# Kernel optimization log

Hardware: AMD Instinct MI355X
Metric: run time of the kernel (lower is better)

## Reference

```python
import math
import jax
import jax.numpy as jnp
from jax import lax

D_MODEL = 1024
BATCH = 8
SEQ = 4096
DEPTH = 4

EPS = 1e-6
POOL_WINDOWS = (2, 4, 8, 16)
POOL_GROUP = D_MODEL // 8
POOL_WIDTH = len(POOL_WINDOWS) * POOL_GROUP
DIL_PAIRS = ((128, 1), (512, 4), (2048, 16))
DIL_HEADS_PER_GROUP = 4
DIL_HEADS = len(DIL_PAIRS) * DIL_HEADS_PER_GROUP
DIL_HEAD_DIM = 64
DIL_QKV_WIDTH = DIL_HEADS * DIL_HEAD_DIM
DIL_OUT_WIDTH = DIL_HEADS_PER_GROUP * DIL_HEAD_DIM
REL_BUCKETS = 32
REL_MAX_DIST = 2048
SB_HEADS = 4
SB_HEAD_DIM = 128
SB_WIDTH = SB_HEADS * SB_HEAD_DIM
SB_BLOCK = 128
S5_WIDTH = D_MODEL // 2
S5_CH = 16
S5_GROUPS = S5_WIDTH // S5_CH
S5_STATE = 64
FFN_HIDDEN = ((8 * D_MODEL + 3 * 256 - 1) // (3 * 256)) * 256
N_BRANCHES = 4
IN_WIDTH = POOL_WIDTH + 3 * DIL_QKV_WIDTH + 3 * SB_WIDTH + S5_WIDTH
BRANCH_WIDTHS = (POOL_WIDTH, DIL_OUT_WIDTH, SB_WIDTH, S5_WIDTH)
BRANCH_WIDTH = sum(BRANCH_WIDTHS)


def rmsnorm(x, g):
    xf = x.astype(jnp.float32)
    y = xf * lax.rsqrt(jnp.mean(xf * xf, axis=-1, keepdims=True) + EPS)
    return (y * g.astype(jnp.float32)).astype(x.dtype)


def pool_mixer(u, w_grp, scale):
    B_, S_, _ = u.shape
    uf = u.astype(jnp.float32)
    cs = jnp.concatenate([jnp.zeros_like(uf[:, :1]), jnp.cumsum(uf, axis=1)], axis=1)
    t = jnp.arange(S_)
    outs = []
    for gi, w in enumerate(POOL_WINDOWS):
        sl = slice(gi * POOL_GROUP, (gi + 1) * POOL_GROUP)
        lo = jnp.maximum(t + 1 - w, 0)
        cnt = (t + 1 - lo).astype(jnp.float32)
        mean = (cs[:, 1:, sl] - cs[:, lo, sl]) / cnt[None, :, None]
        outs.append(mean - uf[:, :, sl])
    p = jnp.stack(outs, axis=2)
    y = jnp.einsum('bsgc,gcd->bsgd', p, w_grp.astype(jnp.float32)).reshape(B_, S_, POOL_WIDTH)
    return (y * scale.astype(jnp.float32)).astype(u.dtype)


def t5_bucket(dist):
    exact = REL_BUCKETS // 2
    df = jnp.maximum(dist, 1).astype(jnp.float32)
    large = exact + (jnp.log(df / exact) / math.log(REL_MAX_DIST / exact)
                     * (REL_BUCKETS - exact)).astype(jnp.int32)
    large = jnp.minimum(large, REL_BUCKETS - 1)
    return jnp.where(dist < exact, dist, large)


def dilated_group(q, k, v, bias_tab, window, dil):
    B_, S_, H, E = q.shape
    band = window // dil
    L = S_ // dil
    nb = -(-L // band)
    Lp = nb * band

    def to_sub(a):
        a = a.reshape(B_, L, dil, H, E).transpose(0, 2, 3, 1, 4)
        return jnp.pad(a, ((0, 0), (0, 0), (0, 0), (0, Lp - L), (0, 0)))

    def band_keys(a):
        a = jnp.pad(a, ((0, 0), (0, 0), (0, 0), (band, 0), (0, 0))).reshape(B_, dil, H, nb + 1, band, E)
        return jnp.concatenate([a[:, :, :, :-1], a[:, :, :, 1:]], axis=4)

    qb = to_sub(q).reshape(B_, dil, H, nb, band, E)
    kb = band_keys(to_sub(k))
    vb = band_keys(to_sub(v))
    i = jnp.arange(band)[:, None]
    c = jnp.arange(2 * band)[None, :]
    dist_sub = band + i - c
    in_band = (dist_sub >= 0) & (dist_sub <= band)
    n = jnp.arange(nb)[:, None, None]
    mask = in_band[None] & ((n > 0) | (c[None] >= band))
    buckets = t5_bucket(jnp.clip(dist_sub, 0, band) * dil)
    bias = bias_tab.astype(jnp.float32)[buckets].transpose(2, 0, 1)
    s = jnp.einsum('bdhnqe,bdhnke->bdhnqk', qb, kb, preferred_element_type=jnp.float32) / math.sqrt(E)
    s = jnp.where(mask[None, None, None], s + bias[None, None, :, None], -1e30)
    m = jnp.max(s, axis=-1, keepdims=True)
    p = jnp.exp(s - m)
    den = jnp.sum(p, axis=-1, keepdims=True)
    o = jnp.einsum('bdhnqk,bdhnke->bdhnqe', p, vb.astype(jnp.float32)) / den
    lse = (m + jnp.log(den))[..., 0]
    o = o.reshape(B_, dil, H, Lp, E)[:, :, :, :L].transpose(0, 3, 1, 2, 4).reshape(B_, S_, H, E)
    lse = lse.reshape(B_, dil, H, Lp)[:, :, :, :L].transpose(0, 3, 1, 2).reshape(B_, S_, H)
    return o, lse


def dilated_attention(qkv, rel_bias):
    B_, S_ = qkv.shape[:2]
    outs, lses = [], []
    for g, (window, dil) in enumerate(DIL_PAIRS):
        hs = slice(g * DIL_HEADS_PER_GROUP, (g + 1) * DIL_HEADS_PER_GROUP)
        o, lse = dilated_group(qkv[:, :, 0, hs], qkv[:, :, 1, hs], qkv[:, :, 2, hs],
                               rel_bias[:, hs], window, dil)
        outs.append(o)
        lses.append(lse)
    o = jnp.stack(outs, axis=0)
    alpha = jax.nn.softmax(jnp.stack(lses, axis=0), axis=0)
    y = jnp.sum(alpha[..., None] * o, axis=0)
    return y.reshape(B_, S_, DIL_OUT_WIDTH).astype(qkv.dtype)


def stick_breaking_attention(qkv):
    B_, S_, _, H, E = qkv.shape
    nb = S_ // SB_BLOCK
    qh = qkv[:, :, 0].transpose(0, 2, 1, 3)
    kh = qkv[:, :, 1].transpose(0, 2, 1, 3)
    vh = qkv[:, :, 2].transpose(0, 2, 1, 3).astype(jnp.float32)
    qblk = qh.reshape(B_, H, nb, SB_BLOCK, E).transpose(2, 0, 1, 3, 4)
    key_pos = jnp.arange(S_)

    def one_block(args):
        qb, bi = args
        z = jnp.einsum('bhqe,bhke->bhqk', qb, kh, preferred_element_type=jnp.float32) / math.sqrt(E)
        q_pos = bi * SB_BLOCK + jnp.arange(SB_BLOCK)
        mask = key_pos[None, :] < q_pos[:, None]
        log_not = jnp.where(mask, jax.nn.log_sigmoid(-z), 0.0)
        excl = lax.cumsum(log_not, axis=3, reverse=True) - log_not
        w = jnp.where(mask, jnp.exp(jax.nn.log_sigmoid(z) + excl), 0.0)
        return jnp.einsum('bhqk,bhke->bhqe', w, vh)

    o = lax.map(one_block, (qblk, jnp.arange(nb)))
    return o.transpose(1, 0, 3, 2, 4).reshape(B_, S_, SB_WIDTH).astype(qkv.dtype)


def s5_mixer(u, a_re, a_im, log_dt, b_re, b_im, c_re, c_im, d_skip, w_glu):
    B_, S_, _ = u.shape
    f32 = jnp.float32
    uf = u.astype(f32).reshape(B_, S_, S5_GROUPS, S5_CH)
    lam = lax.complex(a_re.astype(f32), a_im.astype(f32))
    dt = jnp.exp(log_dt.astype(f32))[:, None]
    lam_bar = jnp.exp(lam * dt)
    b_t = lax.complex(b_re.astype(f32), b_im.astype(f32))
    b_bar = ((lam_bar - 1.0) / lam)[:, :, None] * b_t
    bu = jnp.einsum('gpc,bsgc->bsgp', b_bar, uf.astype(jnp.complex64))
    a = jnp.broadcast_to(lam_bar, (1, S_) + lam_bar.shape)

    def combine(left, right):
        a_l, b_l = left
        a_r, b_r = right
        return a_r * a_l, a_r * b_l + b_r

    _, h = lax.associative_scan(combine, (a, bu), axis=1)
    c_t = lax.complex(c_re.astype(f32), c_im.astype(f32))
    y = jnp.real(jnp.einsum('gcp,bsgp->bsgc', c_t, h)) + d_skip.astype(f32).reshape(S5_GROUPS, S5_CH) * uf
    y = jax.nn.gelu(y.reshape(B_, S_, S5_WIDTH))
    gl = y @ w_glu.astype(f32)
    y = gl[..., :S5_WIDTH] * jax.nn.sigmoid(gl[..., S5_WIDTH:])
    return y.astype(u.dtype)


def setup_inputs(seed: int = 0) -> dict:
    key = jax.random.key(seed)
    ks = jax.random.split(key, 22)
    nrm = jax.random.normal
    f32 = jnp.float32
    x = nrm(ks[0], (BATCH, SEQ, D_MODEL), f32)
    attn_norm_g = 1.0 + 0.02 * nrm(ks[1], (DEPTH, D_MODEL), f32)
    w_in = nrm(ks[2], (DEPTH, D_MODEL, IN_WIDTH), f32) * D_MODEL ** -0.5
    pool_w = nrm(ks[3], (DEPTH, len(POOL_WINDOWS), POOL_GROUP, POOL_GROUP), f32) * POOL_GROUP ** -0.5
    pool_scale = 1.0 + 0.02 * nrm(ks[4], (DEPTH, POOL_WIDTH), f32)
    rel_bias = 0.5 * nrm(ks[5], (REL_BUCKETS, DIL_HEADS), f32)
    s5_a_re = -0.5 + 0.01 * nrm(ks[6], (DEPTH, S5_GROUPS, S5_STATE), f32)
    s5_a_im = jnp.pi * jnp.arange(S5_STATE, dtype=f32)[None, None, :] + 0.01 * nrm(ks[7], (DEPTH, S5_GROUPS, S5_STATE), f32)
    s5_log_dt = jax.random.uniform(ks[8], (DEPTH, S5_GROUPS), f32, minval=math.log(1e-3), maxval=math.log(1e-1))
    s5_b_re = nrm(ks[9], (DEPTH, S5_GROUPS, S5_STATE, S5_CH), f32) * (2 * S5_CH) ** -0.5
    s5_b_im = nrm(ks[10], (DEPTH, S5_GROUPS, S5_STATE, S5_CH), f32) * (2 * S5_CH) ** -0.5
    s5_c_re = nrm(ks[11], (DEPTH, S5_GROUPS, S5_CH, S5_STATE), f32) * S5_STATE ** -0.5
    s5_c_im = nrm(ks[12], (DEPTH, S5_GROUPS, S5_CH, S5_STATE), f32) * S5_STATE ** -0.5
    s5_d = nrm(ks[13], (DEPTH, S5_WIDTH), f32)
    s5_w_glu = nrm(ks[14], (DEPTH, S5_WIDTH, 2 * S5_WIDTH), f32) * S5_WIDTH ** -0.5
    row_scale = jnp.concatenate([jnp.full((w,), w ** -0.5, f32) for w in BRANCH_WIDTHS])
    w_branch = nrm(ks[15], (DEPTH, BRANCH_WIDTH, D_MODEL), f32) * row_scale[None, :, None]
    w_gate = nrm(ks[16], (DEPTH, N_BRANCHES, D_MODEL, D_MODEL), f32) * D_MODEL ** -0.5
    w_out = nrm(ks[17], (DEPTH, D_MODEL, D_MODEL), f32) * D_MODEL ** -0.5
    ffn_norm_g = 1.0 + 0.02 * nrm(ks[18], (DEPTH, D_MODEL), f32)
    w_up = nrm(ks[19], (DEPTH, D_MODEL, 2 * FFN_HIDDEN), f32) * D_MODEL ** -0.5
    w_down = nrm(ks[20], (DEPTH, FFN_HIDDEN, D_MODEL), f32) * FFN_HIDDEN ** -0.5
    final_norm_g = 1.0 + 0.02 * nrm(ks[21], (D_MODEL,), f32)
    return {'x': x, 'attn_norm_g': attn_norm_g, 'w_in': w_in, 'pool_w': pool_w,
            'pool_scale': pool_scale, 'rel_bias': rel_bias, 's5_a_re': s5_a_re,
            's5_a_im': s5_a_im, 's5_log_dt': s5_log_dt, 's5_b_re': s5_b_re, 's5_b_im': s5_b_im,
            's5_c_re': s5_c_re, 's5_c_im': s5_c_im, 's5_d': s5_d, 's5_w_glu': s5_w_glu,
            'w_branch': w_branch, 'w_gate': w_gate, 'w_out': w_out, 'ffn_norm_g': ffn_norm_g,
            'w_up': w_up, 'w_down': w_down, 'final_norm_g': final_norm_g}


def reference(x, attn_norm_g, w_in, pool_w, pool_scale, rel_bias, s5_a_re, s5_a_im, s5_log_dt,
              s5_b_re, s5_b_im, s5_c_re, s5_c_im, s5_d, s5_w_glu, w_branch, w_gate, w_out,
              ffn_norm_g, w_up, w_down, final_norm_g):
    B_, S_, _ = x.shape
    o1 = POOL_WIDTH
    o2 = o1 + 3 * DIL_QKV_WIDTH
# ... rest of the reference not shown
```

## Files before the change

kernel.hip:

```cpp
#include <hip/hip_runtime.h>
#include <hip/hip_bf16.h>
#include <hip/hip_cooperative_groups.h>
#include <cstdio>
namespace cg = cooperative_groups;

#ifndef ONE_LAUNCH
#define ONE_LAUNCH 1
#endif

typedef unsigned short u16;
using bf16x8 = __attribute__((ext_vector_type(8))) short;
using s16x4  = __attribute__((ext_vector_type(4))) short;
using f32x4  = __attribute__((ext_vector_type(4))) float;
using f32x16 = __attribute__((ext_vector_type(16))) float;
using u32x4  = __attribute__((ext_vector_type(4))) unsigned;
typedef __bf16 bf2_t __attribute__((ext_vector_type(2)));
typedef float f2_t __attribute__((ext_vector_type(2)));
#define DI __device__ __forceinline__
#define LAS __attribute__((address_space(3)))

constexpr int DM = 1024, BATCH = 8, SEQ = 4096, TOK = BATCH * SEQ, DEPTH = 4;
constexpr int INW = 4864, O1 = 512, O2 = 2816, O3 = 4352;
constexpr int FFN = 2816;
constexpr int NTHR = 512;
constexpr int LDS_BYTES = 147456;
constexpr int PH_PER_LAYER = 9, N_PHASES = DEPTH * PH_PER_LAYER + 1;

constexpr size_t WS_PROJ = 0;
constexpr size_t WS_XN   = WS_PROJ + (size_t)TOK * INW * 2;
constexpr size_t WS_PB   = WS_XN + (size_t)TOK * DM * 2;
constexpr size_t WS_MG   = WS_PB + (size_t)TOK * 512 * 2;
constexpr size_t WS_LSE  = WS_MG + (size_t)TOK * DM * 2;
constexpr size_t WS_WIN  = WS_LSE + (size_t)TOK * 12 * 4;
constexpr size_t WS_WG   = WS_WIN + (size_t)INW * DM * 2;
constexpr size_t WS_WB   = WS_WG + (size_t)4 * DM * DM * 2;
constexpr size_t WS_WO   = WS_WB + (size_t)DM * 1792 * 2;
constexpr size_t WS_WUP  = WS_WO + (size_t)DM * DM * 2;
constexpr size_t WS_WDN  = WS_WUP + (size_t)2 * FFN * DM * 2;
constexpr size_t WS_WGLU = WS_WDN + (size_t)DM * FFN * 2;
constexpr size_t WS_BAR  = WS_WGLU + (size_t)DM * 512 * 2;
constexpr size_t WS_END  = WS_BAR + 16384;

struct Params {
  const float* in[22];
  float* out;
  char* ws;
  int ph_lo, ph_hi;
};
typedef const Params __attribute__((address_space(4)))* CP;

DI unsigned pack2(float a, float b) { f2_t v = {a, b}; bf2_t r = __builtin_convertvector(v, bf2_t); return __builtin_bit_cast(unsigned, r); }
DI u16 f2bf(float a) { return (u16)(pack2(a, 0.f) & 0xffffu); }
DI float bf2f(u16 v) { return __uint_as_float(((unsigned)v) << 16); }
DI float bflo(unsigned v) { return __uint_as_float(v << 16); }
DI float bfhi(unsigned v) { return __uint_as_float(v & 0xffff0000u); }
DI void store4bf(u16* p, f32x4 a) { uint2 v; v.x = pack2(a[0], a[1]); v.y = pack2(a[2], a[3]); *(uint2*)p = v; }
DI f32x4 load4bf(const u16* p) { uint2 v = *(const uint2*)p; f32x4 r = {bflo(v.x), bfhi(v.x), bflo(v.y), bfhi(v.y)}; return r; }
DI float fexp2(float x) { return __builtin_amdgcn_exp2f(x); }
DI float flog2(float x) { return __builtin_amdgcn_logf(x); }
DI float frcp(float x) { return __builtin_amdgcn_rcpf(x); }
DI float sigmoidf_(float x) { return frcp(1.f + fexp2(-1.44269504089f * x)); }
DI float siluf_(float x) { return x * sigmoidf_(x); }
DI float gelu_tanh(float x) {
  float u = 0.7978845608028654f * (x + 0.044715f * x * x * x);
// ... 166 lines not shown
struct EpiResid { const float* xin; float* xout; int n0, n1;
  DI void operator()(f32x4& a0, f32x4& a1, int rl, int col, int, int) const {
    f32x4 v0 = *(const f32x4*)(xin + (long)col * DM + n0 + rl), v1 = *(const f32x4*)(xin + (long)col * DM + n1 + rl);
    *(f32x4*)(xout + (long)col * DM + n0 + rl) = v0 + a0; *(f32x4*)(xout + (long)col * DM + n1 + rl) = v1 + a1; } };
DI u16* stash_ptr(u16* base, int ld, int bc0, int j, int tid) { const int L = j * NTHR + tid; return base + (long)(bc0 + (L >> 5)) * ld + (L & 31) * 8; }
DI void unpack8(const u32x4& v, f32x4& lo, f32x4& hi) { lo = f32x4{bflo(v[0]), bfhi(v[0]), bflo(v[1]), bfhi(v[1])}; hi = f32x4{bflo(v[2]), bfhi(v[2]), bflo(v[3]), bfhi(v[3])}; }
struct EpiSig { u16* dst; int ld; int bc0;
  DI void operator()(f32x4& a0, f32x4& a1, int, int, int j, int tid) const {
    f32x4 r0, r1;
    for (int q = 0; q < 4; ++q) { r0[q] = fmaxf(sigmoidf_(a0[q]), 1e-20f); r1[q] = fmaxf(sigmoidf_(a1[q]), 1e-20f); }
    u32x4 v = {pack2(r0[0], r0[1]), pack2(r0[2], r0[3]), pack2(r1[0], r1[1]), pack2(r1[2], r1[3])};
    *(u32x4*)stash_ptr(dst, ld, bc0, j, tid) = v; } };
struct EpiRescale { u16* sc; int ldc; u16* sn; int ldn; int bc0;
  DI void operator()(f32x4& a0, f32x4& a1, int, int, int j, int tid) const {
    const u32x4 vc = *(const u32x4*)stash_ptr(sc, ldc, bc0, j, tid), vn = *(const u32x4*)stash_ptr(sn, ldn, bc0, j, tid);
    f32x4 c0, c1, n0, n1; unpack8(vc, c0, c1); unpack8(vn, n0, n1);
    for (int q = 0; q < 4; ++q) { a0[q] *= c0[q] * frcp(n0[q]); a1[q] *= c1[q] * frcp(n1[q]); } } };
struct EpiFinalGate { static constexpr int NC = 256; u16* mg; int nbase; int bc0;
  DI void tr(const f32x4& a0, const f32x4& a1, int, int, int j, int tid, f32x4& r0, f32x4& r1) const {
    const u32x4 vc = *(const u32x4*)stash_ptr(mg + nbase, DM, bc0, j, tid);
    f32x4 c0, c1; unpack8(vc, c0, c1); r0 = a0 * c0; r1 = a1 * c1; }
  DI u16* out(int row, int ch) const { return mg + (long)row * DM + nbase + ch * 8; } };

DI void phase_rmsnorm(WVP const float* __restrict__ x, const float* __restrict__ g, u16* __restrict__ o) {
  const int BID = get_bid(), GRD = get_grid();
  const int tid = get_tid(WV), wave = wave_of(tid), lane = tid & 63;
  f32x4 gv[4];
  for (int i = 0; i < 4; ++i) gv[i] = *(const f32x4*)(g + i * 256 + lane * 4);
  for (int row = BID * 8 + wave; row < TOK; row += GRD * 8) {
    f32x4 v[4]; float ss = 0.f;
    for (int i = 0; i < 4; ++i) { v[i] = *(const f32x4*)(x + (long)row * DM + i * 256 + lane * 4); ss += v[i][0] * v[i][0] + v[i][1] * v[i][1] + v[i][2] * v[i][2] + v[i][3] * v[i][3]; }
    for (int d = 32; d >= 1; d >>= 1) ss += shflx(ss, d, lane);
    float rs = rsqrtf(ss * (1.f / DM) + 1e-6f);
    for (int i = 0; i < 4; ++i) store4bf(o + (long)row * DM + i * 256 + lane * 4, v[i] * rs * gv[i]);
  }
}
DI void phase_final_norm(WVP float* __restrict__ x, const float* __restrict__ g) {
  const int BID = get_bid(), GRD = get_grid();
  const int tid = get_tid(WV), wave = wave_of(tid), lane = tid & 63;
  f32x4 gv[4];
  for (int i = 0; i < 4; ++i) gv[i] = *(const f32x4*)(g + i * 256 + lane * 4);
  for (int row = BID * 8 + wave; row < TOK; row += GRD * 8) {
    f32x4 v[4]; float ss = 0.f;
    for (int i = 0; i < 4; ++i) { v[i] = *(const f32x4*)(x + (long)row * DM + i * 256 + lane * 4); ss += v[i][0] * v[i][0] + v[i][1] * v[i][1] + v[i][2] * v[i][2] + v[i][3] * v[i][3]; }
    for (int d = 32; d >= 1; d >>= 1) ss += shflx(ss, d, lane);
    float rs = rsqrtf(ss * (1.f / DM) + 1e-6f);
// ... 334 lines not shown
    const float* a_im = pp->in[7] + ((size_t)l * 32 + g) * 64;
    const float dt = __expf(pp->in[8][l * 32 + g]);
    const float* b_re = pp->in[9] + ((size_t)l * 32 + g) * 64 * 16;
    const float* b_im = pp->in[10] + ((size_t)l * 32 + g) * 64 * 16;
    const float* c_re = pp->in[11] + ((size_t)l * 32 + g) * 16 * 64;
    const float* c_im = pp->in[12] + ((size_t)l * 32 + g) * 16 * 64;
    const float* dsk = pp->in[13] + (size_t)l * 512 + g * 16;
    float lr, li;
    { float ar = a_re[lane], ai = a_im[lane]; float mg = expf(ar * dt); float sn, cs; sincosf(ai * dt, &sn, &cs); lr = mg * cs; li = mg * sn; }
    bf16x8 bfrag[4];
    float lam_r[2], lam_i[2];
    for (int half = 0; half < 2; ++half) {
      int ps = 32 * half + l31;
      float ar = a_re[ps], ai = a_im[ps]; float mg = expf(ar * dt); float sn, cs; sincosf(ai * dt, &sn, &cs);
      lam_r[half] = mg * cs; lam_i[half] = mg * sn;
      float xr = mg * cs - 1.f, xi = mg * sn, den = 1.f / (ar * ar + ai * ai);
      float cr = (xr * ar + xi * ai) * den, ci = (xi * ar - xr * ai) * den;
      float vr[8], vi[8];
      for (int j = 0; j < 8; ++j) { float br = b_re[ps * 16 + 8 * h + j], bi = b_im[ps * 16 + 8 * h + j]; vr[j] = cr * br - ci * bi; vi[j] = cr * bi + ci * br; }
      uint4 a = {pack2(vr[0], vr[1]), pack2(vr[2], vr[3]), pack2(vr[4], vr[5]), pack2(vr[6], vr[7])};
      uint4 c = {pack2(vi[0], vi[1]), pack2(vi[2], vi[3]), pack2(vi[4], vi[5]), pack2(vi[6], vi[7])};
      bfrag[half] = __builtin_bit_cast(bf16x8, a); bfrag[2 + half] = __builtin_bit_cast(bf16x8, c);
    }
    u16* ub = proj + ((long)b * SEQ + wave * 512) * INW + O3 + g * 16;
    float hr = 0.f, hi = 0.f;
    __syncthreads();
    if (wave < 7) {
#pragma nounroll
      for (int half = 0; half < 2; ++half) {
        float Hr = 0.f, Hi = 0.f;
        float wre[16], wim[16];
        const float ar = half ? lam_r[1] : lam_r[0], ai = half ? lam_i[1] : lam_i[0];
        const float l2r = ar * ar - ai * ai, l2i = 2.f * ar * ai;
        const float l4r = l2r * l2r - l2i * l2i, l4i = 2.f * l2r * l2i;
        const float l5r = l4r * ar - l4i * ai, l5i = l4r * ai + l4i * ar;
        const float l8r = l4r * l4r - l4i * l4i, l8i = 2.f * l4r * l4i;
        const float l16r = l8r * l8r - l8i * l8i, l16i = 2.f * l8r * l8i;
        const float l32r = l16r * l16r - l16i * l16i, l32i = 2.f * l16r * l16i;
        float cr = h ? 1.f : l4r, ci = h ? 0.f : l4i;
#pragma unroll
        for (int i = 15; i >= 0; --i) {
          wre[i] = cr; wim[i] = ci;
          const float mr = (i & 3) ? ar : l5r, mi = (i & 3) ? ai : l5i;
          const float nr = cr * mr - ci * mi, ni = cr * mi + ci * mr; cr = nr; ci = ni;
        }
        const bf16x8 bfr = half ? bfrag[1] : bfrag[0], bfi = half ? bfrag[3] : bfrag[2];
        bf16x8 au_n = *(const bf16x8*)(ub + (long)l31 * INW + 8 * h);
        f32x16 z; for (int i = 0; i < 16; ++i) z[i] = 0.f;
#pragma nounroll
        for (int ch = 0; ch < 16; ++ch) {
          const bf16x8 au = au_n;
          if (ch + 1 < 16) au_n = *(const bf16x8*)(ub + (long)((ch + 1) * 32 + l31) * INW + 8 * h);
          const f32x16 bre = MFMA32(au, bfr, z), bim = MFMA32(au, bfi, z);
          float sr = 0.f, si = 0.f;
#pragma unroll
          for (int i = 0; i < 16; ++i) { sr += wre[i] * bre[i] - wim[i] * bim[i]; si += wre[i] * bim[i] + wim[i] * bre[i]; }
          sr += shflx(sr, 32, lane); si += shflx(si, 32, lane);
          const float nr = l32r * Hr - l32i * Hi + sr, ni = l32r * Hi + l32i * Hr + si;
          Hr = nr; Hi = ni;
        }
        if (h == 0) { hend[wave * 128 + 32 * half + l31] = Hr; hend[wave * 128 + 64 + 32 * half + l31] = Hi; }
      }
    }
    __syncthreads();
    asm volatile("" : "+s"(c_re), "+s"(c_im), "+s"(dsk));
    bf16x8 cfrag[4];
    { int c = lane & 15, kq = lane >> 4;
      for (int s = 0; s < 4; ++s) {
        float v[8];
        for (int j = 0; j < 8; ++j) { int k = 32 * s + 8 * kq + j; v[j] = k < 64 ? c_re[c * 64 + k] : -c_im[c * 64 + k - 64]; }
        uint4 a = {pack2(v[0], v[1]), pack2(v[2], v[3]), pack2(v[4], v[5]), pack2(v[6], v[7])};
        cfrag[s] = __builtin_bit_cast(bf16x8, a);
      } }
    {
      {
        float pr_ = lr, pi_ = li;
        for (int k = 0; k < 9; ++k) { float nr = pr_ * pr_ - pi_ * pi_, ni = 2.f * pr_ * pi_; pr_ = nr; pi_ = ni; }
        hr = 0.f; hi = 0.f;
        for (int v = 0; v < wave; ++v) { float er = hend[v * 128 + lane], ei = hend[v * 128 + 64 + lane]; float nr = pr_ * hr - pi_ * hi + er, ni = pr_ * hi + pi_ * hr + ei; hr = nr; hi = ni; }
      }
      LAS char* img = (LAS char*)buf;
      const int cch = lane & 15, kqq = lane >> 4, tq = cch >> 2, tp = cch & 3;
      bf16x8 au_n = *(const bf16x8*)(ub + (long)l31 * INW + 8 * h);
      uint2 us_n[2];
      for (int q = 0; q < 2; ++q) us_n[q] = *(const uint2*)(ub + (long)(16 * q + cch) * INW + 4 * kqq);
      const f32x4 d4 = *(const f32x4*)(dsk + 4 * kqq);
#pragma nounroll
      for (int ch = 0; ch < 16; ++ch) {
        u16* up = ub + (long)(ch * 32) * INW;
        const bf16x8 au = au_n;
        uint2 us[2];
        for (int q = 0; q < 2; ++q) us[q] = us_n[q];
        if (ch + 1 < 16) {
          const u16* un = up + (long)32 * INW;
          au_n = *(const bf16x8*)(un + (long)l31 * INW + 8 * h);
          for (int q = 0; q < 2; ++q) us_n[q] = *(const uint2*)(un + (long)(16 * q + cch) * INW + 4 * kqq);
        }
        f32x16 z; for (int i = 0; i < 16; ++i) z[i] = 0.f;
#pragma unroll
        for (int nt = 0; nt < 4; ++nt) {
          const f32x16 bu = MFMA32(au, bfrag[nt], z);
          const int row = (nt >> 1) * 64 + (nt & 1) * 32 + l31;
#pragma unroll
          for (int g4 = 0; g4 < 4; ++g4)
            *(LAS f32x4*)(img + row * 128 + (((2 * g4 + h) ^ (row & 7)) << 4)) = f32x4{bu[4 * g4], bu[4 * g4 + 1], bu[4 * g4 + 2], bu[4 * g4 + 3]};
          __builtin_amdgcn_sched_barrier(0);
        }
        __builtin_amdgcn_wave_barrier();
        {
          float sre[32], sim[32];
#pragma unroll
          for (int c8 = 0; c8 < 8; ++c8) {
            const f32x4 a = *(const LAS f32x4*)(img + lane * 128 + ((c8 ^ (lane & 7)) << 4)), b2 = *(const LAS f32x4*)(img + (64 + lane) * 128 + ((c8 ^ (lane & 7)) << 4));
            for (int q = 0; q < 4; ++q) { sre[4 * c8 + q] = a[q]; sim[4 * c8 + q] = b2[q]; }
          }
#pragma unroll
          for (int t = 0; t < 32; ++t) {
            float nr = lr * hr - li * hi + sre[t], ni = lr * hi + li * hr + sim[t]; hr = nr; hi = ni; sre[t] = hr; sim[t] = hi;
          }
          __builtin_amdgcn_wave_barrier();
#pragma unroll
          for (int c4 = 0; c4 < 4; ++c4) {
            u32x4 wr_ = {pack2(sre[8 * c4], sre[8 * c4 + 1]), pack2(sre[8 * c4 + 2], sre[8 * c4 + 3]), pack2(sre[8 * c4 + 4], sre[8 * c4 + 5]), pack2(sre[8 * c4 + 6], sre[8 * c4 + 7])};
            u32x4 wi_ = {pack2(sim[8 * c4], sim[8 * c4 + 1]), pack2(sim[8 * c4 + 2], sim[8 * c4 + 3]), pack2(sim[8 * c4 + 4], sim[8 * c4 + 5]), pack2(sim[8 * c4 + 6], sim[8 * c4 + 7])};
            const int pc4 = (c4 ^ ((lane >> 2) & 3)) << 4;
            *(LAS u32x4*)(img + lane * 64 + pc4) = wr_; *(LAS u32x4*)(img + (64 + lane) * 64 + pc4) = wi_;
          }
        }
        __builtin_amdgcn_wave_barrier();
#pragma unroll
        for (int mt = 0; mt < 2; ++mt) {
          f32x4 y = {0.f, 0.f, 0.f, 0.f};
#pragma unroll
          for (int s2 = 0; s2 < 4; ++s2) {
            const int clo = ((2 * mt + (tp >> 1)) ^ ((2 * kqq) & 3)) * 16 + (tp & 1) * 8, chi = ((2 * mt + (tp >> 1)) ^ ((2 * kqq + 1) & 3)) * 16 + (tp & 1) * 8;
            const s16x4 lo = __builtin_amdgcn_ds_read_tr16_b64_v4i16((LAS s16x4*)(img + (32 * s2 + 8 * kqq + tq) * 64 + clo));
            const s16x4 hi4 = __builtin_amdgcn_ds_read_tr16_b64_v4i16((LAS s16x4*)(img + (32 * s2 + 8 * kqq + 4 + tq) * 64 + chi));
            const bf16x8 hb = __builtin_shufflevector(lo, hi4, 0, 1, 2, 3, 4, 5, 6, 7);
            y = MFMA16(cfrag[s2], hb, y);
          }
          f32x4 o4;
          o4[0] = gelu_tanh(y[0] + d4[0] * bflo(us[mt].x)); o4[1] = gelu_tanh(y[1] + d4[1] * bfhi(us[mt].x));
          o4[2] = gelu_tanh(y[2] + d4[2] * bflo(us[mt].y)); o4[3] = gelu_tanh(y[3] + d4[3] * bfhi(us[mt].y));
          store4bf(up + (long)(16 * mt + cch) * INW + 4 * kqq, o4);
        }
        __builtin_amdgcn_wave_barrier();
      }
    }
    __syncthreads();
  }
}


#define XB_TMO      128
#define XB_XCNT(j)  (256  + 64 * (j))
#define XB_XSUB(j)  (1280 + 64 * (j))
#define XB_XGEN(j)  (2304 + 64 * (j))
#define XB_TOP      3328
#define XB_TOPGEN   3392
#define XCD_BAR_WORDS 3456
#define XB_SPIN_CAP (1u << 22)
DI unsigned xb_ld(unsigned* p)              { return __hip_atomic_load(p, __ATOMIC_RELAXED, __HIP_MEMORY_SCOPE_AGENT); }
DI unsigned xb_add(unsigned* p, unsigned v) { return __hip_atomic_fetch_add(p, v, __ATOMIC_RELAXED, __HIP_MEMORY_SCOPE_AGENT); }
DI unsigned xb_xcc_id() { return (unsigned)__builtin_amdgcn_s_getreg((3 << 11) | 20) & 0xFu; }
#define XB_SPIN(cond, bar) do { unsigned _sp = 0; while (cond) { __builtin_amdgcn_s_sleep(1); \
    if ((++_sp & 255u) == 0u) { if (xb_ld(&(bar)[XB_TMO])) break; if (_sp > XB_SPIN_CAP) { atomicAdd(&(bar)[XB_TMO], 1u); break; } } } } while (0)
struct XcdBarrier { unsigned* bar; unsigned x; volatile LAS unsigned* st; };
DI XcdBarrier xcd_barrier_post(unsigned* bar, volatile LAS unsigned* st) {
  XcdBarrier b; b.bar = bar; b.x = xb_xcc_id(); b.st = st;
  if (threadIdx.x == 0) (void)xb_add(&bar[XB_XCNT(b.x)], 1u);
// ... 31 lines not shown
      else XB_SPIN(xb_ld(&bar[XB_TOPGEN]) == tg, bar);
      __builtin_amdgcn_fence(__ATOMIC_ACQUIRE, "agent");
      xb_add(&bar[XB_XGEN(b.x)], 1u);
      asm volatile("s_waitcnt vmcnt(0)" ::: "memory");
    } else {
      XB_SPIN(xb_ld(&bar[XB_XGEN(b.x)]) == gen, bar);
      __builtin_amdgcn_fence(__ATOMIC_ACQUIRE, "agent");
      asm volatile("s_waitcnt vmcnt(0)" ::: "memory");
    }
  }
  __syncthreads();
}

__global__ void __launch_bounds__(NTHR) mega(Params p) {
  extern __shared__ __attribute__((aligned(16))) char smem[];

  const int ph_lo = p.ph_lo, ph_hi = p.ph_hi;
  const int WV = __builtin_amdgcn_readfirstlane(threadIdx.x >> 6);
  volatile LAS unsigned* xst = (volatile LAS unsigned*)(smem + LDS_BYTES - 16);
  if (threadIdx.x == 0) { xst[0] = 0u; xst[1] = 0u; }
  __syncthreads();
  (void)xcd_barrier_post((unsigned*)(p.ws + WS_BAR), xst);
  for (int ph = ph_lo; ph < ph_hi; ++ph) {
    if (ph == ph_lo + 1) cg::this_grid().sync();
    else if (ph > ph_lo) {
      CP pb_ = (CP)__builtin_amdgcn_kernarg_segment_ptr(); asm volatile("" : "+s"(pb_));
      XcdBarrier xbar; xbar.bar = (unsigned*)(pb_->ws + WS_BAR); xbar.x = xb_xcc_id(); xbar.st = (volatile LAS unsigned*)(smem + LDS_BYTES - 16);
      xcd_barrier(xbar);
    }
    const int BID = get_bid(), G = get_grid();
    CP pp = (CP)__builtin_amdgcn_kernarg_segment_ptr(); asm volatile("" : "+s"(pp));
    char* ws = pp->ws;
    u16* proj = (u16*)(ws + WS_PROJ);
    u16* xn = (u16*)(ws + WS_XN);
    u16* pb = (u16*)(ws + WS_PB);
    u16* mg = (u16*)(ws + WS_MG);
    float* lse = (float*)(ws + WS_LSE);
    u16* hbuf = proj;
    const u16* WIN = (const u16*)(ws + WS_WIN); const u16* WG = (const u16*)(ws + WS_WG); const u16* WB = (const u16*)(ws + WS_WB);
    const u16* WO = (const u16*)(ws + WS_WO); const u16* WUP = (const u16*)(ws + WS_WUP); const u16* WDN = (const u16*)(ws + WS_WDN);
    const u16* WGLU = (const u16*)(ws + WS_WGLU);
    float* xres = pp->out;
    const int l = ph / PH_PER_LAYER, k = ph % PH_PER_LAYER;
    if (ph == N_PHASES - 1) { phase_final_norm(WV, xres, pp->in[21]); continue; }
    const float* xin = (l == 0) ? pp->in[0] : xres;
    switch (k) {
      case 0: {
        phase_rmsnorm(WV, xin, pp->in[1] + (size_t)l * DM, xn);
        phase_wprep(WV, pp, l, smem);
      } break;
      case 1: {
        const int nR = INW / 256, nC = TOK / 256, nwg = nR * nC;
        for (int id = BID; id < nwg; id += G) {
          int pr, pc; tile_map(id, nwg, nR, nC, pr, pc);
          EpiStore2 E{proj, INW, pr * 256, pr * 256 + 128};
          gemm_tile_staged(WV, smem, WIN, DM, pr * 256, pr * 256 + 128, xn, DM, pc * 256, DM, E);
        }
      } break;
      case 2: {
        mix_s5(WV, pp, l, proj, smem);
        mix_sb(WV, proj, smem);
        mix_dil(WV, proj, lse, pp->in[5], smem);
        mix_pool(WV, proj, pb);
      } break;
      case 3: {
        const int nR = 4, nC = TOK / 256, nwg = nR * nC;
        for (int id = BID; id < nwg; id += G) {
          int pr, pc; tile_map(id, nwg, nR, nC, pr, pc);
          EpiGated<1> E{proj, INW, O2 + 512 + pr * 128};
          gemm_tile_staged(WV, smem, WGLU, 512, pr * 128, 512 + pr * 128, proj + O3, INW, pc * 256, 512, E);
        }
// ... 13 lines not shown
          AccT acc = {};
#pragma nounroll
          for (int b = 0; b < 4; ++b) {
            const int Kb = (b == 1) ? 256 : 512, ldy = (b == 0) ? 512 : INW;
            const u16* yb = (b == 0) ? pb : proj + (b == 1 ? O1 : (b == 2 ? O2 : O2 + 512));
            const u16* wb = WB + DM * (b == 0 ? 0 : (b == 1 ? 512 : (b == 2 ? 768 : 1280)));
            gemm_core(WV, smem, wb, Kb, pr * 256, pr * 256 + 128, yb, ldy, pc * 256, Kb, acc);
            if (b < 3) {
              const int q = pr * 3 + b, q1 = q + 1;
              u16* sc = proj + (q < 8 ? 768 + 256 * q : (q < 10 ? 256 * (q - 8) : 3840 + 256 * (q - 10)));
              u16* sn = (b == 2) ? mg + pr * 256 : proj + (q1 < 8 ? 768 + 256 * q1 : (q1 < 10 ? 256 * (q1 - 8) : 3840 + 256 * (q1 - 10)));
              EpiRescale E2{sc, INW, sn, b == 2 ? DM : INW, pc * 256};
              apply_epi(WV, acc, pc * 256, E2);
            }
          }
          EpiFinalGate E3{mg, pr * 256, pc * 256};
          apply_epi_staged(WV, smem, acc, pc * 256, E3);
        }
      } break;
      case 5: {
        const int nR = 4, nC = TOK / 256, nwg = nR * nC;
        for (int id = BID; id < nwg; id += G) {
          int pr, pc; tile_map(id, nwg, nR, nC, pr, pc);
          EpiResid E{xin, xres, pr * 256, pr * 256 + 128};
          gemm_tile(WV, smem, WO, DM, pr * 256, pr * 256 + 128, mg, DM, pc * 256, DM, E);
        }
      } break;
      case 6: phase_rmsnorm(WV, xres, pp->in[18] + (size_t)l * DM, xn); break;
      case 7: {
        const int nR = FFN / 128, nC = TOK / 256, nwg = nR * nC;
        for (int id = BID; id < nwg; id += G) {
          int pr, pc; tile_map(id, nwg, nR, nC, pr, pc);
          EpiGated<0> E{hbuf, FFN, pr * 128};
          gemm_tile_staged(WV, smem, WUP, DM, pr * 128, FFN + pr * 128, xn, DM, pc * 256, DM, E);
        }
      } break;
      case 8: {
        const int nR = 4, nC = TOK / 256, nwg = nR * nC;
        for (int id = BID; id < nwg; id += G) {
          int pr, pc; tile_map(id, nwg, nR, nC, pr, pc);
          EpiResid E{xres, xres, pr * 256, pr * 256 + 128};
          gemm_tile(WV, smem, WDN, FFN, pr * 256, pr * 256 + 128, hbuf, FFN, pc * 256, FFN, E);
        }
      } break;
    }
  }
}

extern "C" void kernel_launch(void* const* d_in, const int* in_sizes, int n_in, void* d_out, int out_size,
                              void* d_ws, size_t ws_size, hipStream_t stream) {
  static int grid = 0;
  if (grid == 0) {
    if (n_in != 22 || ws_size < WS_END) { fprintf(stderr, "kernel_launch: unexpected n_in %d / ws_size %zu (need %zu)\n", n_in, ws_size, (size_t)WS_END); grid = -1; return; }
    int dev = 0, cus = 0, per_cu = 0;
    hipGetDevice(&dev);
    hipDeviceGetAttribute(&cus, hipDeviceAttributeMultiprocessorCount, dev);
    if (hipFuncSetAttribute((const void*)mega, hipFuncAttributeMaxDynamicSharedMemorySize, LDS_BYTES) != hipSuccess) { fprintf(stderr, "hipFuncSetAttribute failed\n"); grid = -1; return; }
    if (hipOccupancyMaxActiveBlocksPerMultiprocessor(&per_cu, (const void*)mega, NTHR, LDS_BYTES) != hipSuccess || per_cu < 1) { fprintf(stderr, "occupancy query failed (%d)\n", per_cu); per_cu = 1; (void)hipGetLastError(); }
    grid = cus * per_cu;
  }
  if (grid < 0) return;
  if (hipMemsetAsync((char*)d_ws + WS_BAR, 0, 16384, stream) != hipSuccess) { fprintf(stderr, "memset of barrier words failed\n"); return; }
  Params p{};
  for (int i = 0; i < 22; ++i) p.in[i] = (const float*)d_in[i];
  p.out = (float*)d_out; p.ws = (char*)d_ws;
#if ONE_LAUNCH
  p.ph_lo = 0; p.ph_hi = N_PHASES;
  void* args[] = {&p};
  hipError_t e = hipLaunchCooperativeKernel((const void*)mega, dim3(grid), dim3(NTHR), args, LDS_BYTES, stream);
  if (e != hipSuccess) fprintf(stderr, "cooperative launch failed: %s (grid %d)\n", hipGetErrorString(e), grid);
#else
  for (int ph = 0; ph < N_PHASES; ++ph) {
    p.ph_lo = ph; p.ph_hi = ph + 1;
    hipLaunchKernelGGL(mega, dim3(grid), dim3(NTHR), LDS_BYTES, stream, p);
  }
#endif
}
```

Before: 7.715 ms.

## Fuse residual-add with RMSNorm in GEMM epilogues via cross-block slab reduction

Merges the standalone RMSNorm phases (after the output projection and the FFN down-projection) into the GEMM epilogues. Each tile writes its partial row sums of squares to a global slab tagged with an epoch. It then spin-waits until the four row-tiles covering that token have posted their partials, and writes the normalized bf16 activations directly. This removes one grid-wide phase and barrier per layer, plus a re-read of the fp32 residual, at the cost of spin-waiting that relies on all four tiles being co-resident (there is a timeout fallback). The S5 scan is also restructured so both state halves are processed in one loop over chunks, and the transposed-LDS output path is replaced with a simpler per-element buffer path.

```diff
diff --git a/kernel.hip b/kernel.hip
--- a/kernel.hip
+++ b/kernel.hip
@@ -39,7 +39,8 @@
 constexpr size_t WS_WDN  = WS_WUP + (size_t)2 * FFN * DM * 2;
 constexpr size_t WS_WGLU = WS_WDN + (size_t)DM * FFN * 2;
 constexpr size_t WS_BAR  = WS_WGLU + (size_t)DM * 512 * 2;
-constexpr size_t WS_END  = WS_BAR + 16384;
+constexpr size_t WS_SLAB = WS_BAR + 16384;
+constexpr size_t WS_END  = WS_SLAB + (size_t)128 * 4 * 256 * 8;
 
 struct Params {
   const float* in[22];
@@ -252,6 +253,54 @@
     f32x4 c0, c1; unpack8(vc, c0, c1); r0 = a0 * c0; r1 = a1 * c1; }
   DI u16* out(int row, int ch) const { return mg + (long)row * DM + nbase + ch * 8; } };
 
+typedef unsigned long long u64;
+typedef __attribute__((address_space(1))) u64 gu64;
+struct EpiNormOut { static constexpr int NC = 256; u16* xn; int n0; const float* g; const float* rsb; int bc0;
+  DI void tr(const f32x4& a0, const f32x4& a1, int rl, int col, int, int, f32x4& r0, f32x4& r1) const {
+    const float rs = rsb[col - bc0];
+    const f32x4 g0 = *(const f32x4*)(g + n0 + rl), g1 = *(const f32x4*)(g + n0 + HALF + rl);
+    r0 = a0 * g0 * rs; r1 = a1 * g1 * rs; }
+  DI u16* out(int row, int ch) const { return xn + (long)row * DM + n0 + ch * 8; } };
+DI void resid_norm_epi(WVP char* smem, AccT& acc, int bc0, const float* xin, float* xout, int n0, int pc, int pr, unsigned epoch,
+                       u64* slab, const float* g, u16* xn, bool write_norm) {
+  const int t2 = get_tid(WV);
+  const int wid2 = wave_of(t2), lane2 = t2 & 63, wr2 = wid2 >> 2, wc2 = wid2 & 3, fr2 = lane2 & 15, fq2 = lane2 >> 4;
+  float* part = (float*)(smem + 139264);
+  float* rsb = part + 512;
+  float sq[2][2] = {{0.f, 0.f}, {0.f, 0.f}};
+  for (int bj = 0; bj < 2; ++bj) for (int m = 0; m < 4; ++m) {
+    for (int n = 0; n < 2; ++n) {
+      const int rl = wr2 * 64 + m * 16 + fq2 * 4, col = bc0 + bj * HALF + wc2 * 32 + n * 16 + fr2;
+      const f32x4 v0 = *(const f32x4*)(xin + (long)col * DM + n0 + rl) + acc[0][bj][m][n], v1 = *(const f32x4*)(xin + (long)col * DM + n0 + HALF + rl) + acc[1][bj][m][n];
+      *(f32x4*)(xout + (long)col * DM + n0 + rl) = v0; *(f32x4*)(xout + (long)col * DM + n0 + HALF + rl) = v1;
+      acc[0][bj][m][n] = v0; acc[1][bj][m][n] = v1;
+      sq[bj][n] += v0[0] * v0[0] + v0[1] * v0[1] + v0[2] * v0[2] + v0[3] * v0[3] + v1[0] * v1[0] + v1[1] * v1[1] + v1[2] * v1[2] + v1[3] * v1[3];
+    }
+    if (m & 1) __builtin_amdgcn_sched_barrier(0);
+  }
+  for (int bj = 0; bj < 2; ++bj) for (int n = 0; n < 2; ++n) {
+    float sv = sq[bj][n]; sv += shflx(sv, 16, lane2); sv += shflx(sv, 32, lane2);
+    if (fq2 == 0) part[wr2 * 256 + bj * HALF + wc2 * 32 + n * 16 + fr2] = sv;
+  }
+  __syncthreads();
+  if (t2 < 256) {
+    const float tot = part[t2] + part[256 + t2];
+    __hip_atomic_store((gu64*)(slab + ((size_t)(pc * 4 + pr) * 256 + t2)), ((u64)epoch << 32) | (u64)__float_as_uint(tot), __ATOMIC_RELAXED, __HIP_MEMORY_SCOPE_AGENT);
+    gu64* gb = (gu64*)(slab + ((size_t)(pc * 4) * 256 + t2));
+    float sum = 0.f;
+    for (unsigned spins = 0;; ++spins) {
+      bool ok = true; sum = 0.f;
+#pragma unroll
+      for (int q = 0; q < 4; ++q) { const u64 x = __hip_atomic_load(gb + q * 256, __ATOMIC_RELAXED, __HIP_MEMORY_SCOPE_AGENT); ok &= (unsigned)(x >> 32) == epoch; sum += __uint_as_float((unsigned)x); }
+      if (__all(ok) || spins > (1u << 22)) break;
+      __builtin_amdgcn_s_sleep(1);
+    }
+    rsb[t2] = rsqrtf(sum * (1.f / DM) + 1e-6f);
+  }
+  __syncthreads();
+  if (write_norm) { EpiNormOut E{xn, n0, g, rsb, bc0}; apply_epi_staged(WV, smem, acc, bc0, E); }
+}
+
 DI void phase_rmsnorm(WVP const float* __restrict__ x, const float* __restrict__ g, u16* __restrict__ o) {
   const int BID = get_bid(), GRD = get_grid();
   const int tid = get_tid(WV), wave = wave_of(tid), lane = tid & 63;
@@ -632,48 +681,6 @@
       uint4 c = {pack2(vi[0], vi[1]), pack2(vi[2], vi[3]), pack2(vi[4], vi[5]), pack2(vi[6], vi[7])};
       bfrag[half] = __builtin_bit_cast(bf16x8, a); bfrag[2 + half] = __builtin_bit_cast(bf16x8, c);
     }
-    u16* ub = proj + ((long)b * SEQ + wave * 512) * INW + O3 + g * 16;
-    float hr = 0.f, hi = 0.f;
-    __syncthreads();
-    if (wave < 7) {
-#pragma nounroll
-      for (int half = 0; half < 2; ++half) {
-        float Hr = 0.f, Hi = 0.f;
-        float wre[16], wim[16];
-        const float ar = half ? lam_r[1] : lam_r[0], ai = half ? lam_i[1] : lam_i[0];
-        const float l2r = ar * ar - ai * ai, l2i = 2.f * ar * ai;
-        const float l4r = l2r * l2r - l2i * l2i, l4i = 2.f * l2r * l2i;
-        const float l5r = l4r * ar - l4i * ai, l5i = l4r * ai + l4i * ar;
-        const float l8r = l4r * l4r - l4i * l4i, l8i = 2.f * l4r * l4i;
-        const float l16r = l8r * l8r - l8i * l8i, l16i = 2.f * l8r * l8i;
-        const float l32r = l16r * l16r - l16i * l16i, l32i = 2.f * l16r * l16i;
-        float cr = h ? 1.f : l4r, ci = h ? 0.f : l4i;
-#pragma unroll
-        for (int i = 15; i >= 0; --i) {
-          wre[i] = cr; wim[i] = ci;
-          const float mr = (i & 3) ? ar : l5r, mi = (i & 3) ? ai : l5i;
-          const float nr = cr * mr - ci * mi, ni = cr * mi + ci * mr; cr = nr; ci = ni;
-        }
-        const bf16x8 bfr = half ? bfrag[1] : bfrag[0], bfi = half ? bfrag[3] : bfrag[2];
-        bf16x8 au_n = *(const bf16x8*)(ub + (long)l31 * INW + 8 * h);
-        f32x16 z; for (int i = 0; i < 16; ++i) z[i] = 0.f;
-#pragma nounroll
-        for (int ch = 0; ch < 16; ++ch) {
-          const bf16x8 au = au_n;
-          if (ch + 1 < 16) au_n = *(const bf16x8*)(ub + (long)((ch + 1) * 32 + l31) * INW + 8 * h);
-          const f32x16 bre = MFMA32(au, bfr, z), bim = MFMA32(au, bfi, z);
-          float sr = 0.f, si = 0.f;
-#pragma unroll
-          for (int i = 0; i < 16; ++i) { sr += wre[i] * bre[i] - wim[i] * bim[i]; si += wre[i] * bim[i] + wim[i] * bre[i]; }
-          sr += shflx(sr, 32, lane); si += shflx(si, 32, lane);
-          const float nr = l32r * Hr - l32i * Hi + sr, ni = l32r * Hi + l32i * Hr + si;
-          Hr = nr; Hi = ni;
-        }
-        if (h == 0) { hend[wave * 128 + 32 * half + l31] = Hr; hend[wave * 128 + 64 + 32 * half + l31] = Hi; }
-      }
-    }
-    __syncthreads();
-    asm volatile("" : "+s"(c_re), "+s"(c_im), "+s"(dsk));
     bf16x8 cfrag[4];
     { int c = lane & 15, kq = lane >> 4;
       for (int s = 0; s < 4; ++s) {
@@ -682,80 +689,115 @@
         uint4 a = {pack2(v[0], v[1]), pack2(v[2], v[3]), pack2(v[4], v[5]), pack2(v[6], v[7])};
         cfrag[s] = __builtin_bit_cast(bf16x8, a);
       } }
-    {
-      {
+    const float dskip = dsk[lane & 15];
+    u16* ub = proj + ((long)b * SEQ + wave * 512) * INW + O3 + g * 16;
+    float hr = 0.f, hi = 0.f;
+    __syncthreads();
+    if (wave < 7) {
+      float Hr[2] = {0.f, 0.f}, Hi[2] = {0.f, 0.f};
+      float wre[2][16], wim[2][16], l32r[2], l32i[2];
+      for (int half = 0; half < 2; ++half) {
+        const float ar = lam_r[half], ai = lam_i[half];
+        const float l2r = ar * ar - ai * ai, l2i = 2.f * ar * ai;
+        const float l4r = l2r * l2r - l2i * l2i, l4i = 2.f * l2r * l2i;
+        const float l5r = l4r * ar - l4i * ai, l5i = l4r * ai + l4i * ar;
+        const float l8r = l4r * l4r - l4i * l4i, l8i = 2.f * l4r * l4i;
+        const float l16r = l8r * l8r - l8i * l8i, l16i = 2.f * l8r * l8i;
+        l32r[half] = l16r * l16r - l16i * l16i; l32i[half] = 2.f * l16r * l16i;
+        float cr = h ? 1.f : l4r, ci = h ? 0.f : l4i;
+#pragma unroll
+        for (int i = 15; i >= 0; --i) {
+          wre[half][i] = cr; wim[half][i] = ci;
+          const float mr = (i & 3) ? ar : l5r, mi = (i & 3) ? ai : l5i;
+          const float nr = cr * mr - ci * mi, ni = cr * mi + ci * mr; cr = nr; ci = ni;
+        }
+      }
+      bf16x8 au_n = *(const bf16x8*)(ub + (long)l31 * INW + 8 * h);
+      f32x16 z; for (int i = 0; i < 16; ++i) z[i] = 0.f;
+#pragma nounroll
+      for (int ch = 0; ch < 16; ++ch) {
+        const bf16x8 au = au_n;
+        if (ch + 1 < 16) au_n = *(const bf16x8*)(ub + (long)((ch + 1) * 32 + l31) * INW + 8 * h);
+#pragma unroll
+        for (int half = 0; half < 2; ++half) {
+          const f32x16 bre = MFMA32(au, bfrag[half], z), bim = MFMA32(au, bfrag[2 + half], z);
+          float sr = 0.f, si = 0.f;
+#pragma unroll
+          for (int i = 0; i < 16; ++i) { sr += wre[half][i] * bre[i] - wim[half][i] * bim[i]; si += wre[half][i] * bim[i] + wim[half][i] * bre[i]; }
+          sr += shflx(sr, 32, lane); si += shflx(si, 32, lane);
+          const float nr = l32r[half] * Hr[half] - l32i[half] * Hi[half] + sr, ni = l32r[half] * Hi[half] + l32i[half] * Hr[half] + si;
+          Hr[half] = nr; Hi[half] = ni;
+        }
+      }
+      if (h == 0) {
+        hend[wave * 128 + l31] = Hr[0]; hend[wave * 128 + 64 + l31] = Hi[0];
+        hend[wave * 128 + 32 + l31] = Hr[1]; hend[wave * 128 + 96 + l31] = Hi[1];
+      }
+    }
+    __syncthreads();
+    for (int pass = 1; pass < 2; ++pass) {
+      if (pass == 1) {
         float pr_ = lr, pi_ = li;
         for (int k = 0; k < 9; ++k) { float nr = pr_ * pr_ - pi_ * pi_, ni = 2.f * pr_ * pi_; pr_ = nr; pi_ = ni; }
         hr = 0.f; hi = 0.f;
         for (int v = 0; v < wave; ++v) { float er = hend[v * 128 + lane], ei = hend[v * 128 + 64 + lane]; float nr = pr_ * hr - pi_ * hi + er, ni = pr_ * hi + pi_ * hr + ei; hr = nr; hi = ni; }
       }
-      LAS char* img = (LAS char*)buf;
-      const int cch = lane & 15, kqq = lane >> 4, tq = cch >> 2, tp = cch & 3;
-      bf16x8 au_n = *(const bf16x8*)(ub + (long)l31 * INW + 8 * h);
-      uint2 us_n[2];
-      for (int q = 0; q < 2; ++q) us_n[q] = *(const uint2*)(ub + (long)(16 * q + cch) * INW + 4 * kqq);
-      const f32x4 d4 = *(const f32x4*)(dsk + 4 * kqq);
+      if (pass == 1 || wave < 7) {
+        const int cch = lane & 15, kqq = lane >> 4;
+        bf16x8 au_n = *(const bf16x8*)(ub + (long)l31 * INW + 8 * h);
+        u16 us_n[8] = {0, 0, 0, 0, 0, 0, 0, 0};
+        if (pass == 1) for (int q = 0; q < 8; ++q) us_n[q] = ub[(long)(16 * (q >> 2) + 4 * kqq + (q & 3)) * INW + cch];
 #pragma nounroll
-      for (int ch = 0; ch < 16; ++ch) {
-        u16* up = ub + (long)(ch * 32) * INW;
-        const bf16x8 au = au_n;
-        uint2 us[2];
-        for (int q = 0; q < 2; ++q) us[q] = us_n[q];
-        if (ch + 1 < 16) {
-          const u16* un = up + (long)32 * INW;
-          au_n = *(const bf16x8*)(un + (long)l31 * INW + 8 * h);
-          for (int q = 0; q < 2; ++q) us_n[q] = *(const uint2*)(un + (long)(16 * q + cch) * INW + 4 * kqq);
-        }
-        f32x16 z; for (int i = 0; i < 16; ++i) z[i] = 0.f;
-#pragma unroll
-        for (int nt = 0; nt < 4; ++nt) {
-          const f32x16 bu = MFMA32(au, bfrag[nt], z);
-          const int row = (nt >> 1) * 64 + (nt & 1) * 32 + l31;
-#pragma unroll
-          for (int g4 = 0; g4 < 4; ++g4)
-            *(LAS f32x4*)(img + row * 128 + (((2 * g4 + h) ^ (row & 7)) << 4)) = f32x4{bu[4 * g4], bu[4 * g4 + 1], bu[4 * g4 + 2], bu[4 * g4 + 3]};
-          __builtin_amdgcn_sched_barrier(0);
-        }
-        __builtin_amdgcn_wave_barrier();
-        {
-          float sre[32], sim[32];
-#pragma unroll
-          for (int c8 = 0; c8 < 8; ++c8) {
-            const f32x4 a = *(const LAS f32x4*)(img + lane * 128 + ((c8 ^ (lane & 7)) << 4)), b2 = *(const LAS f32x4*)(img + (64 + lane) * 128 + ((c8 ^ (lane & 7)) << 4));
-            for (int q = 0; q < 4; ++q) { sre[4 * c8 + q] = a[q]; sim[4 * c8 + q] = b2[q]; }
+        for (int ch = 0; ch < 16; ++ch) {
+          u16* up = ub + (long)(ch * 32) * INW;
+          const bf16x8 au = au_n;
+          u16 us[8];
+          for (int q = 0; q < 8; ++q) us[q] = us_n[q];
+          if (ch + 1 < 16) {
+            const u16* un = up + (long)32 * INW;
+            au_n = *(const bf16x8*)(un + (long)l31 * INW + 8 * h);
+            if (pass == 1) for (int q = 0; q < 8; ++q) us_n[q] = un[(long)(16 * (q >> 2) + 4 * kqq + (q & 3)) * INW + cch];
           }
-#pragma unroll
-          for (int t = 0; t < 32; ++t) {
-            float nr = lr * hr - li * hi + sre[t], ni = lr * hi + li * hr + sim[t]; hr = nr; hi = ni; sre[t] = hr; sim[t] = hi;
+          f32x16 z; for (int i = 0; i < 16; ++i) z[i] = 0.f;
+          for (int nt = 0; nt < 4; ++nt) {
+            f32x16 bu = MFMA32(au, bfrag[nt], z);
+            for (int i = 0; i < 16; ++i) buf[crow(i, h) * RSF + (nt >> 1) * 64 + (nt & 1) * 32 + l31] = bu[i];
           }
           __builtin_amdgcn_wave_barrier();
-#pragma unroll
-          for (int c4 = 0; c4 < 4; ++c4) {
-            u32x4 wr_ = {pack2(sre[8 * c4], sre[8 * c4 + 1]), pack2(sre[8 * c4 + 2], sre[8 * c4 + 3]), pack2(sre[8 * c4 + 4], sre[8 * c4 + 5]), pack2(sre[8 * c4 + 6], sre[8 * c4 + 7])};
-            u32x4 wi_ = {pack2(sim[8 * c4], sim[8 * c4 + 1]), pack2(sim[8 * c4 + 2], sim[8 * c4 + 3]), pack2(sim[8 * c4 + 4], sim[8 * c4 + 5]), pack2(sim[8 * c4 + 6], sim[8 * c4 + 7])};
-            const int pc4 = (c4 ^ ((lane >> 2) & 3)) << 4;
-            *(LAS u32x4*)(img + lane * 64 + pc4) = wr_; *(LAS u32x4*)(img + (64 + lane) * 64 + pc4) = wi_;
+          {
+            float sre[32], sim[32];
+#pragma unroll
+            for (int t = 0; t < 32; ++t) { sre[t] = buf[t * RSF + lane]; sim[t] = buf[t * RSF + 64 + lane]; }
+#pragma unroll
+            for (int t = 0; t < 32; ++t) {
+              float nr = lr * hr - li * hi + sre[t], ni = lr * hi + li * hr + sim[t]; hr = nr; hi = ni; sre[t] = hr; sim[t] = hi;
+            }
+            if (pass == 1) {
+#pragma unroll
+              for (int t = 0; t < 32; ++t) { buf[t * RSF + lane] = sre[t]; buf[t * RSF + 64 + lane] = sim[t]; }
+            }
           }
-        }
-        __builtin_amdgcn_wave_barrier();
-#pragma unroll
-        for (int mt = 0; mt < 2; ++mt) {
-          f32x4 y = {0.f, 0.f, 0.f, 0.f};
-#pragma unroll
-          for (int s2 = 0; s2 < 4; ++s2) {
-            const int clo = ((2 * mt + (tp >> 1)) ^ ((2 * kqq) & 3)) * 16 + (tp & 1) * 8, chi = ((2 * mt + (tp >> 1)) ^ ((2 * kqq + 1) & 3)) * 16 + (tp & 1) * 8;
-            const s16x4 lo = __builtin_amdgcn_ds_read_tr16_b64_v4i16((LAS s16x4*)(img + (32 * s2 + 8 * kqq + tq) * 64 + clo));
-            const s16x4 hi4 = __builtin_amdgcn_ds_read_tr16_b64_v4i16((LAS s16x4*)(img + (32 * s2 + 8 * kqq + 4 + tq) * 64 + chi));
-            const bf16x8 hb = __builtin_shufflevector(lo, hi4, 0, 1, 2, 3, 4, 5, 6, 7);
-            y = MFMA16(cfrag[s2], hb, y);
+          __builtin_amdgcn_wave_barrier();
+          if (pass == 1) {
+            for (int mt = 0; mt < 2; ++mt) {
+              f32x4 y = {0.f, 0.f, 0.f, 0.f};
+              for (int s2 = 0; s2 < 4; ++s2) {
+                const float* hp = buf + (16 * mt + cch) * RSF + 32 * s2 + 8 * kqq;
+                f32x4 x0 = *(const f32x4*)hp, x1 = *(const f32x4*)(hp + 4);
+                uint4 a = {pack2(x0[0], x0[1]), pack2(x0[2], x0[3]), pack2(x1[0], x1[1]), pack2(x1[2], x1[3])};
+                y = MFMA16(__builtin_bit_cast(bf16x8, a), cfrag[s2], y);
+              }
+              for (int j = 0; j < 4; ++j) {
+                int t = 16 * mt + 4 * kqq + j;
+                float yv = y[j] + dskip * bf2f(us[4 * mt + j]);
+                up[(long)t * INW + cch] = f2bf(gelu_tanh(yv));
+              }
+            }
+            __builtin_amdgcn_wave_barrier();
           }
-          f32x4 o4;
-          o4[0] = gelu_tanh(y[0] + d4[0] * bflo(us[mt].x)); o4[1] = gelu_tanh(y[1] + d4[1] * bfhi(us[mt].x));
-          o4[2] = gelu_tanh(y[2] + d4[2] * bflo(us[mt].y)); o4[3] = gelu_tanh(y[3] + d4[3] * bfhi(us[mt].y));
-          store4bf(up + (long)(16 * mt + cch) * INW + 4 * kqq, o4);
-        }
-        __builtin_amdgcn_wave_barrier();
-      }
+        }
+      }
+      if (pass == 0) { hend[wave * 128 + lane] = hr; hend[wave * 128 + 64 + lane] = hi; __syncthreads(); }
     }
     __syncthreads();
   }
@@ -833,6 +875,7 @@
   __syncthreads();
   (void)xcd_barrier_post((unsigned*)(p.ws + WS_BAR), xst);
   for (int ph = ph_lo; ph < ph_hi; ++ph) {
+    if (ph != N_PHASES - 1 && ph % PH_PER_LAYER == 6) continue;
     if (ph == ph_lo + 1) cg::this_grid().sync();
     else if (ph > ph_lo) {
       CP pb_ = (CP)__builtin_amdgcn_kernarg_segment_ptr(); asm volatile("" : "+s"(pb_));
@@ -857,7 +900,7 @@
     const float* xin = (l == 0) ? pp->in[0] : xres;
     switch (k) {
       case 0: {
-        phase_rmsnorm(WV, xin, pp->in[1] + (size_t)l * DM, xn);
+        if (l == 0) phase_rmsnorm(WV, xin, pp->in[1] + (size_t)l * DM, xn);
         phase_wprep(WV, pp, l, smem);
       } break;
       case 1: {
@@ -917,11 +960,11 @@
         const int nR = 4, nC = TOK / 256, nwg = nR * nC;
         for (int id = BID; id < nwg; id += G) {
           int pr, pc; tile_map(id, nwg, nR, nC, pr, pc);
-          EpiResid E{xin, xres, pr * 256, pr * 256 + 128};
-          gemm_tile(WV, smem, WO, DM, pr * 256, pr * 256 + 128, mg, DM, pc * 256, DM, E);
+          AccT acc = {};
+          gemm_core(WV, smem, WO, DM, pr * 256, pr * 256 + 128, mg, DM, pc * 256, DM, acc);
+          resid_norm_epi(WV, smem, acc, pc * 256, xin, xres, pr * 256, pc, pr, (unsigned)(ph + 1), (u64*)(ws + WS_SLAB), pp->in[18] + (size_t)l * DM, xn, true);
         }
       } break;
-      case 6: phase_rmsnorm(WV, xres, pp->in[18] + (size_t)l * DM, xn); break;
       case 7: {
         const int nR = FFN / 128, nC = TOK / 256, nwg = nR * nC;
         for (int id = BID; id < nwg; id += G) {
@@ -934,8 +977,9 @@
         const int nR = 4, nC = TOK / 256, nwg = nR * nC;
         for (int id = BID; id < nwg; id += G) {
           int pr, pc; tile_map(id, nwg, nR, nC, pr, pc);
-          EpiResid E{xres, xres, pr * 256, pr * 256 + 128};
-          gemm_tile(WV, smem, WDN, FFN, pr * 256, pr * 256 + 128, hbuf, FFN, pc * 256, FFN, E);
+          AccT acc = {};
+          gemm_core(WV, smem, WDN, FFN, pr * 256, pr * 256 + 128, hbuf, FFN, pc * 256, FFN, acc);
+          resid_norm_epi(WV, smem, acc, pc * 256, xres, xres, pr * 256, pc, pr, (unsigned)(ph + 1), (u64*)(ws + WS_SLAB), pp->in[1] + (size_t)(l < DEPTH - 1 ? l + 1 : l) * DM, xn, l < DEPTH - 1);
         }
       } break;
     }
@@ -955,7 +999,7 @@
     grid = cus * per_cu;
   }
   if (grid < 0) return;
-  if (hipMemsetAsync((char*)d_ws + WS_BAR, 0, 16384, stream) != hipSuccess) { fprintf(stderr, "memset of barrier words failed\n"); return; }
+  if (hipMemsetAsync((char*)d_ws + WS_BAR, 0, WS_END - WS_BAR, stream) != hipSuccess) { fprintf(stderr, "memset of barrier words failed\n"); return; }
   Params p{};
   for (int i = 0; i < 22; ++i) p.in[i] = (const float*)d_in[i];
   p.out = (float*)d_out; p.ws = (char*)d_ws;
```

Result: no change. 7.592 ms (-1.6%).
